# Kernel tuning notes

Hardware: AMD Instinct MI355X
Metric: run time of the kernel (lower is better)

Reference implementation:

```python
"""Hybrid decoder trunk: DEPTH layers, each with parallel head groups (Hymba-style).

Each layer computes:
  h   = RMSNorm(x)
  P   = h @ W_in   one combined projection whose columns are partitioned among
                   gMLP (u, v), Mamba-2 SSD (z, xBC, dt) and MLA (c_q, c_kv, k_rope)
  mix = concat[ gMLP chunked spatial gating (4 heads x 64),
                Mamba-2 SSD, grouped B/C, causal conv, SiLU gate (6 heads x 64),
                MLA with low-rank q/kv and decoupled rotary key (6 heads, v dim 64) ]
  x   = x + mix @ W_out
  x   = x + SquaredReLU-MLP(RMSNorm(x))
then a final RMSNorm.

Input : x (BATCH, SEQ, D_MODEL) float32 plus per-layer parameters stacked on a leading DEPTH axis.
Output: (BATCH, SEQ, D_MODEL).
"""
import math
import jax, jax.numpy as jnp
from jax import lax

D_MODEL = 1024
BATCH = 1
SEQ = 16384
DEPTH = 4

CHUNK = 128
D_MIX = D_MODEL
GMLP_HEADS = 4
GMLP_HEAD_DIM = 64
GMLP_W = GMLP_HEADS * GMLP_HEAD_DIM
SSD_HEADS = 6
SSD_HEAD_DIM = 64
SSD_W = SSD_HEADS * SSD_HEAD_DIM
SSD_GROUPS = 2
SSD_STATE = 64
SSD_CONV = 4
SSD_XBC = SSD_W + 2 * SSD_GROUPS * SSD_STATE
MLA_HEADS = 6
MLA_NOPE = 64
MLA_ROPE = 32
MLA_V = 64
MLA_W = MLA_HEADS * MLA_V
MLA_Q_RANK = 384
MLA_KV_RANK = 256
ROPE_BASE = 10000.0
D_FF = 4 * D_MODEL
EPS = 1e-6
IN_WIDTHS = (2 * GMLP_W, SSD_W, SSD_XBC, SSD_HEADS, MLA_Q_RANK, MLA_KV_RANK, MLA_ROPE)
D_IN = sum(IN_WIDTHS)


def rmsnorm(x, g):
    xf = x.astype(jnp.float32)
    var = jnp.mean(xf * xf, axis=-1, keepdims=True)
    return (xf * lax.rsqrt(var + EPS)).astype(x.dtype) * g


def split_cols(proj):
    idx, acc = [], 0
    for w in IN_WIDTHS[:-1]:
        acc += w
        idx.append(acc)
    return jnp.split(proj, idx, axis=-1)


def rope_tables(S):
    half = MLA_ROPE // 2
    pos = jnp.arange(S, dtype=jnp.float32)
    inv_freq = jnp.power(ROPE_BASE, -jnp.arange(half, dtype=jnp.float32) / half)
    ang = pos[:, None] * inv_freq[None, :]
    return jnp.cos(ang), jnp.sin(ang)


def apply_rope(x, cos, sin):
    c = cos[None, :, None, :].astype(x.dtype)
    s = sin[None, :, None, :].astype(x.dtype)
    x1, x2 = jnp.split(x, 2, axis=-1)
    return jnp.concatenate([x1 * c - x2 * s, x2 * c + x1 * s], axis=-1)


def gmlp_mixer(uv, v_norm_g, w_s, b_s):
    """Chunked spatial gating unit: u * (W_s v + b), W_s causal within 128-position chunks."""
    Bsz, S, _ = uv.shape
    nc = S // CHUNK
    uv = jax.nn.gelu(uv)
    u, v = jnp.split(uv, 2, axis=-1)
    v = rmsnorm(v, v_norm_g).reshape(Bsz, nc, CHUNK, GMLP_HEADS, GMLP_HEAD_DIM)
    causal = jnp.tril(jnp.ones((CHUNK, CHUNK), dtype=w_s.dtype))
    mixed = jnp.einsum('hts,bcshd->bcthd', w_s * causal, v)
    mixed = mixed + b_s.T[None, None, :, :, None]
    return u * mixed.reshape(Bsz, S, GMLP_W)


def causal_depthwise_conv(x, w, b):
    K, C = w.shape
    out = lax.conv_general_dilated(
        x, w[:, None, :], window_strides=(1,), padding=((K - 1, 0),),
        dimension_numbers=('NWC', 'WIO', 'NWC'), feature_group_count=C)
    return out + b


def ssd_mixer(z, xbc, dt_raw, conv_w, conv_b, dt_bias, a_log, d_skip, norm_g):
    """Mamba-2 SSD with grouped B/C, chunked (intra-chunk quadratic + inter-chunk scan)."""
    Bsz, S, _ = xbc.shape
    nc = S // CHUNK
    hpg = SSD_HEADS // SSD_GROUPS
    xbc = jax.nn.silu(causal_depthwise_conv(xbc, conv_w, conv_b))
    xs, Bm, Cm = jnp.split(xbc, [SSD_W, SSD_W + SSD_GROUPS * SSD_STATE], axis=-1)
    xs_c = xs.reshape(Bsz, nc, CHUNK, SSD_HEADS, SSD_HEAD_DIM)
    B_c = Bm.reshape(Bsz, nc, CHUNK, SSD_GROUPS, SSD_STATE)
    C_c = Cm.reshape(Bsz, nc, CHUNK, SSD_GROUPS, SSD_STATE)
    dt = jax.nn.softplus((dt_raw + dt_bias).astype(jnp.float32))
    A = -jnp.exp(a_log.astype(jnp.float32))
    dt_h = dt.reshape(Bsz, nc, CHUNK, SSD_HEADS).transpose(0, 1, 3, 2)
    a_h = jnp.cumsum(dt_h * A[None, None, :, None], axis=-1)
    causal = jnp.tril(jnp.ones((CHUNK, CHUNK), dtype=bool))
    seg = a_h[..., :, None] - a_h[..., None, :]
    decay = jnp.exp(jnp.where(causal, seg, -jnp.inf))
    cb = jnp.einsum('bctgn,bcsgn->bcgts', C_c, B_c)
    cb_h = jnp.repeat(cb, hpg, axis=2)
    w = cb_h * decay * dt_h[:, :, :, None, :]
    y_diag = jnp.einsum('bchts,bcshp->bcthp', w, xs_c)
    B_h = jnp.repeat(B_c, hpg, axis=3)
    C_h = jnp.repeat(C_c, hpg, axis=3)
    decay_to_end = jnp.exp(a_h[..., -1:] - a_h) * dt_h
    states = jnp.einsum('bchs,bcshn,bcshp->bchpn', decay_to_end, B_h, xs_c)
    chunk_decay = jnp.exp(a_h[..., -1])

    def step(h, inp):
        dec, st = inp
        return dec[:, :, None, None] * h + st, h

    h0 = jnp.zeros((Bsz, SSD_HEADS, SSD_HEAD_DIM, SSD_STATE), states.dtype)
    _, h_prev = lax.scan(step, h0, (chunk_decay.transpose(1, 0, 2), states.transpose(1, 0, 2, 3, 4)))
    h_prev = h_prev.transpose(1, 0, 2, 3, 4)
    y_off = jnp.einsum('bcthn,bchpn,bcht->bcthp', C_h, h_prev, jnp.exp(a_h))
    y = y_diag + y_off + xs_c * d_skip[:, None]
    y = y.reshape(Bsz, S, SSD_W).astype(z.dtype)
    yg = (y * jax.nn.silu(z)).reshape(Bsz, S, SSD_GROUPS, SSD_W // SSD_GROUPS)
    return rmsnorm(yg, norm_g.reshape(SSD_GROUPS, -1)).reshape(Bsz, S, SSD_W)


def causal_block_attention(q, k, v, scale):
    Bsz, S, H, Dqk = q.shape
    nq = S // CHUNK
    qb = q.reshape(Bsz, nq, CHUNK, H, Dqk).transpose(1, 0, 3, 2, 4)
    k_pos = jnp.arange(S)

    def one_block(args):
        q_blk, blk = args
        s = jnp.einsum('bhqd,bkhd->bhqk', q_blk, k).astype(jnp.float32) * scale
        q_pos = blk * CHUNK + jnp.arange(CHUNK)
        s = jnp.where(k_pos[None, :] <= q_pos[:, None], s, -jnp.inf)
        p = jax.nn.softmax(s, axis=-1).astype(v.dtype)
        return jnp.einsum('bhqk,bkhd->bqhd', p, v)

    out = lax.map(one_block, (qb, jnp.arange(nq)))
    return out.transpose(1, 0, 2, 3, 4).reshape(Bsz, S, H, v.shape[-1])


def mla_mixer(c_q, c_kv, k_rope_raw, q_norm_g, w_qb, kv_norm_g, w_kvb, cos, sin):
    """Multi-head latent attention: low-rank q and kv, decoupled shared rotary key."""
    Bsz, S, _ = c_q.shape
    q = (rmsnorm(c_q, q_norm_g) @ w_qb).reshape(Bsz, S, MLA_HEADS, MLA_NOPE + MLA_ROPE)
    kv = (rmsnorm(c_kv, kv_norm_g) @ w_kvb).reshape(Bsz, S, MLA_HEADS, MLA_NOPE + MLA_V)
    q_nope, q_rope = jnp.split(q, [MLA_NOPE], axis=-1)
    k_nope, v = jnp.split(kv, [MLA_NOPE], axis=-1)
    q_rope = apply_rope(q_rope, cos, sin)
    k_rope = apply_rope(k_rope_raw[:, :, None, :], cos, sin)
    q = jnp.concatenate([q_nope, q_rope], axis=-1)
    k = jnp.concatenate([k_nope, jnp.broadcast_to(k_rope, (Bsz, S, MLA_HEADS, MLA_ROPE))], axis=-1)
    scale = 1.0 / math.sqrt(MLA_NOPE + MLA_ROPE)
    out = causal_block_attention(q, k, v, scale)
    return out.reshape(Bsz, S, MLA_W)


def squared_relu_mlp(h, w1, w2):
    return jnp.square(jax.nn.relu(h @ w1)) @ w2


def setup_inputs(seed: int = 0) -> dict:
    key = jax.random.key(seed)
    ks = jax.random.split(key, 21)

    def nrm(k, shape, scale):
        return jax.random.normal(k, shape, jnp.float32) * scale

    def gain(k, shape):
        return 1.0 + 0.02 * jax.random.normal(k, shape, jnp.float32)

    dt0 = jnp.exp(jax.random.uniform(ks[8], (DEPTH, SSD_HEADS), jnp.float32,
                                     math.log(1e-3), math.log(1e-1)))
    dt_bias = dt0 + jnp.log(-jnp.expm1(-dt0))
    a_log = jnp.log(jax.random.uniform(ks[9], (DEPTH, SSD_HEADS), jnp.float32, 1.0, 16.0))
    return {
        "x": nrm(ks[0], (BATCH, SEQ, D_MODEL), 1.0),
        "norm_mix_g": gain(ks[1], (DEPTH, D_MODEL)),
        "w_in": nrm(ks[2], (DEPTH, D_MODEL, D_IN), D_MODEL ** -0.5),
        "gmlp_v_norm_g": gain(ks[3], (DEPTH, GMLP_W)),
        "gmlp_w_s": nrm(ks[4], (DEPTH, GMLP_HEADS, CHUNK, CHUNK), CHUNK ** -0.5),
        "gmlp_b_s": gain(ks[5], (DEPTH, GMLP_HEADS, CHUNK)),
        "ssd_conv_w": nrm(ks[6], (DEPTH, SSD_CONV, SSD_XBC), SSD_CONV ** -0.5),
        "ssd_conv_b": nrm(ks[7], (DEPTH, SSD_XBC), 0.02),
        "ssd_dt_bias": dt_bias,
        "ssd_a_log": a_log,
        "ssd_d": 1.0 + 0.1 * jax.random.normal(ks[10], (DEPTH, SSD_HEADS), jnp.float32),
        "ssd_norm_g": gain(ks[11], (DEPTH, SSD_W)),
        "mla_q_norm_g": gain(ks[12], (DEPTH, MLA_Q_RANK)),
        "mla_w_qb": nrm(ks[13], (DEPTH, MLA_Q_RANK, MLA_HEADS * (MLA_NOPE + MLA_ROPE)), MLA_Q_RANK ** -0.5),
        "mla_kv_norm_g": gain(ks[14], (DEPTH, MLA_KV_RANK)),
        "mla_w_kvb": nrm(ks[15], (DEPTH, MLA_KV_RANK, MLA_HEADS * (MLA_NOPE + MLA_V)), MLA_KV_RANK ** -0.5),
        "w_out": nrm(ks[16], (DEPTH, D_MIX, D_MODEL), D_MIX ** -0.5),
        "norm_mlp_g": gain(ks[17], (DEPTH, D_MODEL)),
        "mlp_w1": nrm(ks[18], (DEPTH, D_MODEL, D_FF), D_MODEL ** -0.5),
        "mlp_w2": nrm(ks[19], (DEPTH, D_FF, D_MODEL), D_FF ** -0.5),
        "final_norm_g": gain(ks[20], (D_MODEL,)),
    }


def reference(x, norm_mix_g, w_in, gmlp_v_norm_g, gmlp_w_s, gmlp_b_s, ssd_conv_w, ssd_conv_b,
              ssd_dt_bias, ssd_a_log, ssd_d, ssd_norm_g, mla_q_norm_g, mla_w_qb, mla_kv_norm_g,
              mla_w_kvb, w_out, norm_mlp_g, mlp_w1, mlp_w2, final_norm_g):
    S = x.shape[1]
    cos, sin = rope_tables(S)
    for l in range(DEPTH):
        h = rmsnorm(x, norm_mix_g[l])
        uv, z, xbc, dt_raw, c_q, c_kv, k_rope = split_cols(h @ w_in[l])
        y_a = gmlp_mixer(uv, gmlp_v_norm_g[l], gmlp_w_s[l], gmlp_b_s[l])
        y_b = ssd_mixer(z, xbc, dt_raw, ssd_conv_w[l], ssd_conv_b[l], ssd_dt_bias[l],
                        ssd_a_log[l], ssd_d[l], ssd_norm_g[l])
        y_c = mla_mixer(c_q, c_kv, k_rope, mla_q_norm_g[l], mla_w_qb[l], mla_kv_norm_g[l],
                        mla_w_kvb[l], cos, sin)
        mix = jnp.concatenate([y_a, y_b, y_c], axis=-1)
        x = x + mix @ w_out[l]
        x = x + squared_relu_mlp(rmsnorm(x, norm_mlp_g[l]), mlp_w1[l], mlp_w2[l])
    return rmsnorm(x, final_norm_g)
```

## Files before the change

kernel.hip:

```cpp
#include <hip/hip_runtime.h>
#include <hip/hip_cooperative_groups.h>
#include <cstdio>
#include <cstdint>
namespace cg = cooperative_groups;
namespace pg8 {
#define PG8_LAS __attribute__((address_space(3)))
typedef unsigned short bf16_t;
typedef short bf16x8 __attribute__((ext_vector_type(8)));
typedef float f32x4 __attribute__((ext_vector_type(4)));
typedef unsigned u32x4 __attribute__((ext_vector_type(4)));
constexpr int BM = 256, BK = 64, HALF = 128, HTB = HALF * BK * 2  , STAGE_BYTES = 8 * HTB, NXCD = 8, WGM = 8;

__host__ __device__ __forceinline__ int lds_byte(int r, int c) { const int st = (r >> 4) * 2 + (c >> 5), rr = r & 15, cc = c & 31, ob = rr * 64 + cc * 2; return st * 1024 + (ob ^ (((ob >> 9) & 1) << 5)); }
__host__ __device__ __forceinline__ void stage_rc(int b, int& R, int& C) { const int st = b / 1024, sb = b % 1024, swz = sb ^ (((sb >> 9) & 1) << 5); R = (st >> 1) * 16 + swz / 64; C = (st & 1) * 32 + (swz % 64) / 2; }
__host__ __device__ __forceinline__ int perm32(int rho) { const int n = rho >> 4, i = rho & 15; return 8 * (i >> 2) + 4 * n + (i & 3); }

struct Unit { int pm, pn; };
struct Gemm { const bf16_t* A; const bf16_t* Bt; int M, N, K; };

struct StaticOrder {
    int nM, nN, nwg, G, c;
    __host__ __device__ void init(int M, int N, int G_, int c_) { nM = M / BM; nN = N / BM; nwg = nM * nN; G = G_; c = c_; }
    __host__ __device__ bool next(int i, Unit& u) const {
        const long L = (long)i * G + c; if (L >= nwg) return false;
// ... 122 lines not shown
#undef PG8_LDB
#undef PG8_MMA
#undef PG8_WAIT_V
#undef PG8_WAIT_L
#undef PG8_BAR
#undef PG8_SCHED
}
}

#ifndef PG8_SP2
#define PG8_SP2 true
#endif
#ifndef PG8_ALIGN
#define PG8_ALIGN true
#endif
#define DI __device__ __forceinline__
typedef unsigned short us;
typedef short bf16x8 __attribute__((ext_vector_type(8)));
typedef short s16x4 __attribute__((ext_vector_type(4)));
typedef float f32x4 __attribute__((ext_vector_type(4)));
typedef float f32x16 __attribute__((ext_vector_type(16)));
typedef unsigned u32x4 __attribute__((ext_vector_type(4)));
typedef unsigned u32x2 __attribute__((ext_vector_type(2)));
#define MFMA32(a, b, c) __builtin_amdgcn_mfma_f32_32x32x16_bf16((a), (b), (c), 0, 0, 0)

constexpr int M = 16384, DM = 1024, NL = 4, FF = 4096, DINP = 2304, DIN = 2214;
constexpr float EPS = 1e-6f;
constexpr size_t MiB = 1u << 20;
constexpr size_t WS_CTL = 0, WS_ROPE = 1 * MiB, WS_SSQ = 3 * MiB, WS_DT = 5 * MiB, WS_ACUM = 5 * MiB + 512 * 1024, WS_DEC = 6 * MiB;
constexpr size_t WS_WIN = 8 * MiB, WS_WQB = 12 * MiB + 512 * 1024, WS_WKN = 13 * MiB + 256 * 1024, WS_WV = 13 * MiB + 512 * 1024, WS_WOUT = 14 * MiB, WS_W1 = 16 * MiB, WS_W2 = 24 * MiB;
constexpr size_t WS_XN = 32 * MiB, WS_Y = 32 * MiB  , WS_MIX = 64 * MiB, WS_H = 96 * MiB;
constexpr size_t WS_U = 96 * MiB, WS_V = 104 * MiB, WS_ZS = 112 * MiB, WS_XBC = 124 * MiB, WS_CQ = 144 * MiB, WS_CKV = 156 * MiB, WS_Q = 164 * MiB, WS_K = 182 * MiB, WS_VT = 200 * MiB, WS_CC = 212 * MiB;
constexpr size_t WS_ST = 224 * MiB, WS_SSQX = 236 * MiB, WS_WOUT2 = 238 * MiB, WS_RSTD = 240 * MiB, WS_END = 241 * MiB;
constexpr int LDS_BYTES = 147456;
constexpr float QSCALE = 0.10206207261596575f * 1.4426950408889634f;

DI float bf2f(us b) { return __uint_as_float(((unsigned)b) << 16); }
typedef __bf16 bf16x2_t __attribute__((ext_vector_type(2)));
typedef float f32x2_t __attribute__((ext_vector_type(2)));
DI unsigned pk2(float lo, float hi) { f32x2_t v = {lo, hi}; bf16x2_t b = __builtin_convertvector(v, bf16x2_t); return __builtin_bit_cast(unsigned, b); }
DI us f2bf(float f) { return (us)(pk2(f, 0.f) & 0xffffu); }
DI int crow(int i, int hf) { return (i & 3) + 8 * (i >> 2) + 4 * hf; }
DI float wave_sum(float v) {
#pragma unroll
    for (int o = 1; o < 64; o <<= 1) v += __shfl_xor(v, o);
    return v;
}
DI float gelu_tanh(float x) { const float u = 0.7978845608028654f * (x + 0.044715f * x * x * x); return x * __builtin_amdgcn_rcpf(1.f + __builtin_amdgcn_exp2f(-2.885390081777927f * u)); }
DI float silu(float x) { return x * __builtin_amdgcn_rcpf(1.f + __builtin_amdgcn_exp2f(-1.4426950408889634f * x)); }
DI float softplus(float x) { return x > 20.f ? x : log1pf(__expf(x)); }
DI int rope_src(int j) { const int g = j >> 3, w = j & 7, i = g * 4 + (w & 3); return (w < 4) ? i : 16 + i; }
#define LDS_WAIT() asm volatile("s_waitcnt lgkmcnt(0)" ::: "memory")

DI void mm32(f32x16& acc, const us* A, int lda, const us* B, int ldb, int ksteps, int lane) {
    const int r = lane & 31, hf = lane >> 5;
    const us* ap = A + r * lda + 8 * hf; const us* bp = B + r * ldb + 8 * hf;
    for (int ks = 0; ks < ksteps; ++ks) { const bf16x8 a = *(const bf16x8*)(ap + 16 * ks); const bf16x8 b = *(const bf16x8*)(bp + 16 * ks); acc = MFMA32(a, b, acc); }
}

struct Params { const float* in[21]; float* out; unsigned char* ws; };

template <int MODE> DI int src_col(int r) {
    if (MODE == 0) return r;
    if (MODE == 1) { if (r < 1536) return r; if (r < 2176) return r + 6; if (r < 2208) return 2182 + rope_src(r - 2176); if (r < 2214) return 1536 + (r - 2208); return -1; }
    if (MODE == 2) { if (r >= 576) return -1; const int hd = r / 96, w = r % 96; return w < 64 ? r : hd * 96 + 64 + rope_src(w - 64); }
    if (MODE == 3) { if (r >= 384) return -1; return (r >> 6) * 128 + (r & 63); }
    if (r >= 384) return -1; return (r >> 6) * 128 + 64 + (r & 63);
}
template <int MODE> DI void tr_item(const float* __restrict__ W, int K, int Nsrc, us* WT, const float* gk, float* scr, int item, int nblk, int lane) {
    asm volatile("" : "+v"(lane));
    const int kb = item / nblk, nb = item % nblk, k0 = 64 * kb, n0 = 32 * nb;
    const int sc = src_col<MODE>(n0 + (lane & 31));
#pragma unroll 8
    for (int i = 0; i < 32; ++i) { const int kk = 2 * i + (lane >> 5); float v = sc >= 0 ? W[(size_t)(k0 + kk) * Nsrc + sc] : 0.f; if (gk) v *= gk[k0 + kk]; scr[kk * 33 + (lane & 31)] = v; }
    LDS_WAIT();
    const int c = lane & 7;
#pragma unroll
    for (int j = 0; j < 4; ++j) { const int n = (lane >> 3) + 8 * j; const float* s = scr + (8 * c) * 33 + n;
        u32x4 o; o.x = pk2(s[0 * 33], s[1 * 33]); o.y = pk2(s[2 * 33], s[3 * 33]); o.z = pk2(s[4 * 33], s[5 * 33]); o.w = pk2(s[6 * 33], s[7 * 33]);
        *(u32x4*)(WT + (size_t)(n0 + n) * K + k0 + 8 * c) = o; }
    LDS_WAIT();
}

DI void norm_rows_bf16(const float* x, const float* g, us* XN, int gw, int NGW, int lane) {
    asm volatile("" : "+v"(lane));
    f32x4 gv[4];
#pragma unroll
    for (int j = 0; j < 4; ++j) gv[j] = *(const f32x4*)(g + 4 * lane + 256 * j);
    for (int m = gw; m < M; m += NGW) {
        const f32x4* xr = (const f32x4*)(x + (size_t)m * DM) + lane;
        f32x4 v[4]; float s = 0.f;
#pragma unroll
        for (int j = 0; j < 4; ++j) { v[j] = xr[64 * j]; s += (v[j].x * v[j].x + v[j].y * v[j].y) + (v[j].z * v[j].z + v[j].w * v[j].w); }
        const float rstd = rsqrtf(wave_sum(s) * (1.f / DM) + EPS);
        u32x2* o = (u32x2*)(XN + (size_t)m * DM) + lane;
#pragma unroll
        for (int j = 0; j < 4; ++j) { u32x2 w; w.x = pk2(v[j].x * rstd * gv[j].x, v[j].y * rstd * gv[j].y); w.y = pk2(v[j].z * rstd * gv[j].z, v[j].w * rstd * gv[j].w); o[64 * j] = w; }
    }
}
DI void x_to_bf16_ssq(const float* x, us* XB, float* SSQX, int gw, int NGW, int lane) {
    asm volatile("" : "+v"(lane));
    for (int m = gw; m < M; m += NGW) {
        const f32x4* xr = (const f32x4*)(x + (size_t)m * DM) + lane;
        f32x4 v[4]; float s = 0.f;
#pragma unroll
        for (int j = 0; j < 4; ++j) { v[j] = xr[64 * j]; s += (v[j].x * v[j].x + v[j].y * v[j].y) + (v[j].z * v[j].z + v[j].w * v[j].w); }
        s = wave_sum(s);
        u32x2* o = (u32x2*)(XB + (size_t)m * DM) + lane;
#pragma unroll
        for (int j = 0; j < 4; ++j) { u32x2 w; w.x = pk2(v[j].x, v[j].y); w.y = pk2(v[j].z, v[j].w); o[64 * j] = w; }
        if (lane < 32) SSQX[m * 32 + lane] = lane == 0 ? s : 0.f;
    }
}
DI void norm_rows_out(const us* xb, float* out, const float* g, int gw, int NGW, int lane) {
    asm volatile("" : "+v"(lane));
    f32x4 gv[4];
#pragma unroll
    for (int j = 0; j < 4; ++j) gv[j] = *(const f32x4*)(g + 4 * lane + 256 * j);
    for (int m = gw; m < M; m += NGW) {
        const u32x2* xr = (const u32x2*)(xb + (size_t)m * DM) + lane;
        f32x4 v[4]; float s = 0.f;
#pragma unroll
        for (int j = 0; j < 4; ++j) { const u32x2 w = xr[64 * j]; v[j] = (f32x4){__uint_as_float(w.x << 16), __uint_as_float(w.x & 0xffff0000u), __uint_as_float(w.y << 16), __uint_as_float(w.y & 0xffff0000u)};
            s += (v[j].x * v[j].x + v[j].y * v[j].y) + (v[j].z * v[j].z + v[j].w * v[j].w); }
        const float rstd = rsqrtf(wave_sum(s) * (1.f / DM) + EPS);
        f32x4* o = (f32x4*)(out + (size_t)m * DM) + lane;
#pragma unroll
        for (int j = 0; j < 4; ++j) o[64 * j] = v[j] * rstd * gv[j];
    }
}

using pg8::Unit;
DI void st_bf16x8(us* p, f32x4 a, f32x4 b) { u32x4 w; w.x = pk2(a[0], a[1]); w.y = pk2(a[2], a[3]); w.z = pk2(b[0], b[1]); w.w = pk2(b[2], b[3]); *(u32x4*)p = w; }
DI float sq8(f32x4 a, f32x4 b) { return (a[0] * a[0] + a[1] * a[1]) + (a[2] * a[2] + a[3] * a[3]) + (b[0] * b[0] + b[1] * b[1]) + (b[2] * b[2] + b[3] * b[3]); }

DI float rstd_x(const float* SSQX, int row) {
    const f32x4* p = (const f32x4*)(SSQX + (size_t)row * 32); f32x4 s = p[0];
#pragma unroll
    for (int j = 1; j < 8; ++j) s += p[j];
    return rsqrtf(((s[0] + s[1]) + (s[2] + s[3])) * (1.f / DM) + EPS);
}
DI void prep_rstd(const pg8::StaticOrder& S, const float* SSQX, float* RSTD) {
    int tid = threadIdx.x; asm volatile("" : "+v"(tid));
    Unit u;
    for (int i = 0; S.next(i, u); ++i) {
        const int row = u.pm * 256 + (tid >> 1);
        const f32x4* p = (const f32x4*)(SSQX + (size_t)row * 32 + (tid & 1) * 16);
        const f32x4 s = (p[0] + p[1]) + (p[2] + p[3]);
        float t = (s[0] + s[1]) + (s[2] + s[3]); t += __shfl_xor(t, 1);
        if ((tid & 1) == 0) RSTD[row] = rsqrtf(t * (1.f / DM) + EPS);
    }
    asm volatile("s_waitcnt vmcnt(0)" ::: "memory");
    __syncthreads();
}
struct EpiIn {
    static constexpr bool PERM = true, AFTER_DRAIN = false;
    unsigned char* ws;
    DI void operator()(const f32x4 (&acc)[2][2][4][2], const Unit& u, int wr, int wc, int fr, int fq) const {
        asm volatile("" : "+v"(fr), "+v"(fq));
        us* U = (us*)(ws + WS_U); us* V = (us*)(ws + WS_V); us* ZS = (us*)(ws + WS_ZS); us* XBC = (us*)(ws + WS_XBC); us* CQ = (us*)(ws + WS_CQ); us* CKV = (us*)(ws + WS_CKV); us* K = (us*)(ws + WS_K);
        float* SSQ = (float*)(ws + WS_SSQ); float* DT = (float*)(ws + WS_DT); const float* rope = (const float*)(ws + WS_ROPE);
        float rxa[2][4];
#pragma unroll
        for (int ai = 0; ai < 2; ++ai)
#pragma unroll
            for (int m = 0; m < 4; ++m) rxa[ai][m] = ((const float*)(ws + WS_RSTD))[u.pm * 256 + ai * 128 + wr * 64 + m * 16 + fr];
// ... 166 lines not shown
            }
    }
};
DI void ld16bf(const us* p, float* o) {
    const u32x4 a = *(const u32x4*)p, b = *(const u32x4*)(p + 8);
    const unsigned w[8] = {a.x, a.y, a.z, a.w, b.x, b.y, b.z, b.w};
#pragma unroll
    for (int j = 0; j < 8; ++j) { o[2 * j] = __uint_as_float(w[j] << 16); o[2 * j + 1] = __uint_as_float(w[j] & 0xffff0000u); }
}
DI void conv16(const us* XBC, int row, int col, const float* cw, const float* cb, float* o) {
#pragma unroll
    for (int j = 0; j < 16; ++j) o[j] = cb[col + j];
#pragma unroll
    for (int k = 0; k < 4; ++k) {
        const int r = row - 3 + k;
        if (r >= 0) { float x[16]; ld16bf(XBC + (size_t)r * 640 + col, x);
#pragma unroll
            for (int j = 0; j < 16; ++j) o[j] += cw[k * 640 + col + j] * x[j]; }
    }
#pragma unroll
    for (int j = 0; j < 16; ++j) o[j] = silu(o[j]);
}
DI void st16bf(us* p, const float* o) {
    u32x4 a, b; a.x = pk2(o[0], o[1]); a.y = pk2(o[2], o[3]); a.z = pk2(o[4], o[5]); a.w = pk2(o[6], o[7]); b.x = pk2(o[8], o[9]); b.y = pk2(o[10], o[11]); b.z = pk2(o[12], o[13]); b.w = pk2(o[14], o[15]);
    *(u32x4*)p = a; *(u32x4*)(p + 8) = b;
}

struct ConvIn { u32x2 v[7]; f32x4 w[4]; f32x4 b; };
DI void conv4x4_load(ConvIn& ci, const us* XBC, int row0, int col, const float* cw, const float* cb) {
#pragma unroll
    for (int r7 = 0; r7 < 7; ++r7) { const int rr = row0 - 3 + r7; ci.v[r7] = (u32x2){0u, 0u}; if (rr >= 0) ci.v[r7] = *(const u32x2*)(XBC + (size_t)rr * 640 + col); }
#pragma unroll
    for (int k = 0; k < 4; ++k) ci.w[k] = *(const f32x4*)(cw + k * 640 + col);
    ci.b = *(const f32x4*)(cb + col);
}
DI void conv4x4_compute(const ConvIn& ci, float (&o)[4][4]) {
    float x[7][4];
#pragma unroll
    for (int r7 = 0; r7 < 7; ++r7) { const u32x2 v = ci.v[r7];
        x[r7][0] = __uint_as_float(v.x << 16); x[r7][1] = __uint_as_float(v.x & 0xffff0000u); x[r7][2] = __uint_as_float(v.y << 16); x[r7][3] = __uint_as_float(v.y & 0xffff0000u); }
#pragma unroll
    for (int tt = 0; tt < 4; ++tt)
#pragma unroll
        for (int j = 0; j < 4; ++j) o[tt][j] = silu(ci.b[j] + (ci.w[0][j] * x[tt][j] + ci.w[1][j] * x[tt + 1][j]) + (ci.w[2][j] * x[tt + 2][j] + ci.w[3][j] * x[tt + 3][j]));
}
DI void conv4x4(const us* XBC, int row0, int col, const float* cw, const float* cb, float (&o)[4][4]) { ConvIn ci; conv4x4_load(ci, XBC, row0, col, cw, cb); conv4x4_compute(ci, o); }
DI u32x2 pk4(float a, float b, float c, float d) { u32x2 r; r.x = pk2(a, b); r.y = pk2(c, d); return r; }
DI void ssd_item(unsigned char* smem, int c, int g, const us* XBC, const float* DT, const float* cw, const float* cb, const float* dt_bias, const float* a_log, const float* d_skip,
                 us* Y, float* ST, float* ACUM, float* DEC, us* CC) {
    us* Cs = (us*)smem; us* Bs = (us*)(smem + 18432); us* BT = (us*)(smem + 36864); us* XT = (us*)(smem + 54272); us* XS = (us*)(smem + 71680); us* Wm = (us*)(smem + 89088);
    float* av = (float*)(smem + 123904); float* dtv = (float*)(smem + 125440);
    int tid_l = threadIdx.x; asm volatile("" : "+v"(tid_l));
    const int tid = tid_l, wave = tid >> 6, lane = tid & 63, hf = lane >> 5;
    const int t0 = (tid >> 4) * 4, cc = (tid & 15) * 4, row0 = c * 128 + t0;
    if (wave < 3) {
        const int h = 3 * g + wave; const float A = -__expf(a_log[h]), bias = dt_bias[h];
        const int s0 = 2 * lane, s1 = s0 + 1;
        const float dt0 = softplus(DT[(c * 128 + s0) * 8 + h] + bias), dt1 = softplus(DT[(c * 128 + s1) * 8 + h] + bias);
        const float x0 = dt0 * A, x1 = x0 + dt1 * A;
        float incl = x1;
#pragma unroll
        for (int o = 1; o < 64; o <<= 1) { const float y = __shfl_up(incl, o); if (lane >= o) incl += y; }
        const float excl = incl - x1;
        av[wave * 128 + s0] = excl + x0; av[wave * 128 + s1] = excl + x1; dtv[wave * 128 + s0] = dt0; dtv[wave * 128 + s1] = dt1;
        ACUM[(c * 128 + s0) * 8 + h] = excl + x0; ACUM[(c * 128 + s1) * 8 + h] = excl + x1;
        if (lane == 63) DEC[c * 8 + h] = __expf(incl);
    }
    {
        float o[4][4];
        conv4x4(XBC, row0, 384 + 64 * g + cc, cw, cb, o);
#pragma unroll
        for (int tt = 0; tt < 4; ++tt) *(u32x2*)(Bs + (t0 + tt) * 72 + cc) = pk4(o[tt][0], o[tt][1], o[tt][2], o[tt][3]);
#pragma unroll
        for (int j = 0; j < 4; ++j) *(u32x2*)(BT + (cc + j) * 136 + t0) = pk4(o[0][j], o[1][j], o[2][j], o[3][j]);
        conv4x4(XBC, row0, 512 + 64 * g + cc, cw, cb, o);
#pragma unroll
        for (int tt = 0; tt < 4; ++tt) { const u32x2 v = pk4(o[tt][0], o[tt][1], o[tt][2], o[tt][3]); *(u32x2*)(Cs + (t0 + tt) * 72 + cc) = v; *(u32x2*)(CC + (size_t)(row0 + tt) * 128 + 64 * g + cc) = v; }
    }
    __syncthreads();
    const int tb = wave >> 1, sb0 = 2 * (wave & 1);
    f32x16 cbm[2];
#pragma unroll
    for (int i = 0; i < 16; ++i) { cbm[0][i] = 0.f; cbm[1][i] = 0.f; }
    const int tbu = __builtin_amdgcn_readfirstlane(tb), sbu = __builtin_amdgcn_readfirstlane(sb0);
    if (sbu <= tbu) mm32(cbm[0], Cs + tb * 32 * 72, 72, Bs + sb0 * 32 * 72, 72, 4, lane);
    if (sbu + 1 <= tbu) mm32(cbm[1], Cs + tb * 32 * 72, 72, Bs + (sb0 + 1) * 32 * 72, 72, 4, lane);
#pragma unroll 1
    for (int hh = 0; hh < 3; ++hh) {
        const int h = 3 * g + hh;
        {
            float o[4][4];
            conv4x4(XBC, row0, 64 * h + cc, cw, cb, o);
            float dte[4];
#pragma unroll
            for (int tt = 0; tt < 4; ++tt) dte[tt] = __expf(av[hh * 128 + 127] - av[hh * 128 + t0 + tt]) * dtv[hh * 128 + t0 + tt];
#pragma unroll
            for (int j = 0; j < 4; ++j) { *(u32x2*)(XT + (cc + j) * 136 + t0) = pk4(o[0][j], o[1][j], o[2][j], o[3][j]);
                *(u32x2*)(XS + (cc + j) * 136 + t0) = pk4(o[0][j] * dte[0], o[1][j] * dte[1], o[2][j] * dte[2], o[3][j] * dte[3]); }
        }
#pragma unroll
        for (int blk = 0; blk < 2; ++blk) {
            if (sbu + blk > tbu) continue;
            const int s = (sb0 + blk) * 32 + (lane & 31); const float as = av[hh * 128 + s], dts = dtv[hh * 128 + s];
#pragma unroll
            for (int i = 0; i < 16; ++i) { const int t_ = tb * 32 + crow(i, hf);
                float w = cbm[blk][i] * __builtin_amdgcn_exp2f(fminf(av[hh * 128 + t_] - as, 0.f) * 1.4426950408889634f) * dts;
                w = (s <= t_) ? w : 0.f;
                Wm[t_ * 136 + s] = f2bf(w); }
        }
        __syncthreads();
        {
            const int pb = wave & 1; f32x16 acc;
#pragma unroll
            for (int i = 0; i < 16; ++i) acc[i] = 0.f;
            mm32(acc, Wm + tb * 32 * 136, 136, XT + pb * 32 * 136, 136, 2 * (tbu + 1), lane);
            const int p = pb * 32 + (lane & 31); const float dsk = d_skip[h];
#pragma unroll
            for (int i = 0; i < 16; ++i) { const int t_ = tb * 32 + crow(i, hf); Y[(size_t)(c * 128 + t_) * 384 + h * 64 + p] = f2bf(acc[i] + bf2f(XT[p * 136 + t_]) * dsk); }
        }
        if (wave < 4) {
            const int pb = wave >> 1, nb = wave & 1; f32x16 acc;
#pragma unroll
            for (int i = 0; i < 16; ++i) acc[i] = 0.f;
            mm32(acc, XS + pb * 32 * 136, 136, BT + nb * 32 * 136, 136, 8, lane);
            const int n = nb * 32 + (lane & 31);
#pragma unroll
            for (int i = 0; i < 16; ++i) { const int p_ = pb * 32 + crow(i, hf); ST[((size_t)(c * 6 + h) * 64 + p_) * 64 + n] = acc[i]; }
        }
        __syncthreads();
    }
}

DI void gmlp_item(unsigned char* smem, int c, int h, const us* U, const us* V, const float* SSQ, const float* gv, const float* w_s, const float* b_s, us* mix) {
    us* Ws = (us*)smem; us* VTs = (us*)(smem + 34816);
    int tid_l = threadIdx.x; asm volatile("" : "+v"(tid_l));
    const int tid = tid_l, wave = tid >> 6, lane = tid & 63, hf = lane >> 5;
    const int t = tid >> 2, cq = (tid & 3) * 16, row = c * 128 + t;
    {
        const f32x4 a = *(const f32x4*)(SSQ + row * 32), b = *(const f32x4*)(SSQ + row * 32 + 4);
        const float rstd = rsqrtf((((a[0] + a[1]) + (a[2] + a[3])) + ((b[0] + b[1]) + (b[2] + b[3]))) * (1.f / 256.f) + EPS);
        float x[16]; ld16bf(V + (size_t)row * 256 + 64 * h + cq, x);
#pragma unroll
        for (int j = 0; j < 16; ++j) VTs[(cq + j) * 136 + t] = f2bf(x[j] * rstd * gv[64 * h + cq + j]);
        const int s0 = (tid & 3) * 32; const float* wr = w_s + ((size_t)h * 128 + t) * 128 + s0;
#pragma unroll
        for (int q = 0; q < 4; ++q) {
            const f32x4 w0 = *(const f32x4*)(wr + 8 * q), w1 = *(const f32x4*)(wr + 8 * q + 4); f32x4 m0, m1;
#pragma unroll
            for (int e = 0; e < 4; ++e) { m0[e] = (s0 + 8 * q + e <= t) ? w0[e] : 0.f; m1[e] = (s0 + 8 * q + 4 + e <= t) ? w1[e] : 0.f; }
            st_bf16x8(Ws + t * 136 + s0 + 8 * q, m0, m1);
        }
    }
    const int tb = wave >> 1, db = wave & 1, d = db * 32 + (lane & 31);
    float uv[16], bv[16];
#pragma unroll
    for (int i = 0; i < 16; ++i) { const int t_ = tb * 32 + crow(i, hf); uv[i] = bf2f(U[((size_t)c * 128 + t_) * 256 + 64 * h + d]); bv[i] = b_s[h * 128 + t_]; }
    __syncthreads();
    {
        f32x16 acc;
#pragma unroll
        for (int i = 0; i < 16; ++i) acc[i] = 0.f;
        mm32(acc, Ws + tb * 32 * 136, 136, VTs + db * 32 * 136, 136, 2 * (__builtin_amdgcn_readfirstlane(tb) + 1), lane);
#pragma unroll
        for (int i = 0; i < 16; ++i) { const int t_ = tb * 32 + crow(i, hf); const size_t r_ = (size_t)c * 128 + t_;
            mix[r_ * DM + 64 * h + d] = f2bf((acc[i] + bv[i]) * uv[i]); }
    }
    __syncthreads();
}

DI void ssd_final_item(unsigned char* smem, int c, int g, const us* CC, const float* ST, const us* Y, const float* ACUM, const us* ZS, const float* ng, us* mix) {
    us* Cs = (us*)smem; us* HP = (us*)(smem + 18432); float* YG = (float*)(smem + 27648);
    int tid_l = threadIdx.x; asm volatile("" : "+v"(tid_l));
    const int tid = tid_l, wave = tid >> 6, lane = tid & 63, hf = lane >> 5;
    const int t = tid >> 2, cq = (tid & 3) * 16;
    const int hp_p = tid >> 3, hp_n0 = (tid & 7) * 8;
    const int tb = wave >> 1, pb = wave & 1, p = pb * 32 + (lane & 31);
    f32x4 h0, h1;
    { const float* src = ST + ((size_t)(c * 6 + 3 * g) * 64 + hp_p) * 64 + hp_n0; h0 = *(const f32x4*)src; h1 = *(const f32x4*)(src + 4); }
    { const us* src = CC + (size_t)(c * 128 + t) * 128 + 64 * g + cq; *(u32x4*)(Cs + t * 72 + cq) = *(const u32x4*)src; *(u32x4*)(Cs + t * 72 + cq + 8) = *(const u32x4*)(src + 8); }
#pragma unroll 1
    for (int hh = 0; hh < 3; ++hh) {
        const int h = 3 * g + hh;
        st_bf16x8(HP + hp_p * 72 + hp_n0, h0, h1);
        if (hh < 2) { const float* src = ST + ((size_t)(c * 6 + h + 1) * 64 + hp_p) * 64 + hp_n0; h0 = *(const f32x4*)src; h1 = *(const f32x4*)(src + 4); }
        float yv[16], av[16], zv[16];
#pragma unroll
        for (int i = 0; i < 16; ++i) { const size_t r_ = (size_t)c * 128 + tb * 32 + crow(i, hf);
            yv[i] = bf2f(Y[r_ * 384 + h * 64 + p]); av[i] = ACUM[r_ * 8 + h]; zv[i] = bf2f(ZS[r_ * 384 + h * 64 + p]); }
        __syncthreads();
        {
            f32x16 acc;
#pragma unroll
            for (int i = 0; i < 16; ++i) acc[i] = 0.f;
            mm32(acc, Cs + tb * 32 * 72, 72, HP + pb * 32 * 72, 72, 4, lane);
#pragma unroll
            for (int i = 0; i < 16; ++i) { const int t_ = tb * 32 + crow(i, hf);
                YG[t_ * 196 + hh * 64 + p] = (yv[i] + __expf(av[i]) * acc[i]) * zv[i]; }
        }
        __syncthreads();
    }
    {
        const int part = tid & 3; const float* yr = YG + t * 196 + part * 48; float v[48]; float ss = 0.f;
#pragma unroll
        for (int q = 0; q < 12; ++q) { const f32x4 a = *(const f32x4*)(yr + 4 * q); v[4 * q] = a[0]; v[4 * q + 1] = a[1]; v[4 * q + 2] = a[2]; v[4 * q + 3] = a[3]; ss += (a[0] * a[0] + a[1] * a[1]) + (a[2] * a[2] + a[3] * a[3]); }
        ss += __shfl_xor(ss, 1); ss += __shfl_xor(ss, 2);
        const float rstd = rsqrtf(ss * (1.f / 192.f) + EPS);
        const float* gp = ng + 192 * g + part * 48; us* dst = mix + (size_t)(c * 128 + t) * DM + 256 + 192 * g + part * 48;
#pragma unroll
        for (int q = 0; q < 6; ++q) { f32x4 a, b;
#pragma unroll
            for (int e = 0; e < 4; ++e) { a[e] = v[8 * q + e] * rstd * gp[8 * q + e]; b[e] = v[8 * q + 4 + e] * rstd * gp[8 * q + 4 + e]; }
            st_bf16x8(dst + 8 * q, a, b); }
    }
    __syncthreads();
}

constexpr int ATT_NQB = 64, ATT_ITEMS = 960;
DI int att_slot(int h, int qb, int kc) { const int g = qb >> 4, b = qb & 15; const int base = (g == 1) ? 2 * b : (g == 2) ? 32 + 3 * b : 80 + 4 * b; return h * 144 + base + kc; }
DI size_t att_slot_off(int slot) { return (size_t)slot * 16384; }
DI void att_decode(int u, int& h, int& qb, int& kc) {
    if (u < 576) { h = u % 6; const int v = u / 6;
        if (v < 16) { qb = 16 + v; kc = 0; } else if (v < 48) { const int w = v - 16; qb = 32 + (w >> 1); kc = w & 1; } else { const int w = v - 48; qb = 48 + w / 3; kc = w % 3; }
    } else { const int d = u - 576; h = d % 6; const int e = d / 6, q = e & 3; qb = 16 * q + 15 - (e >> 2); kc = q; }
}
constexpr int AT_KB = 64 * 208, AT_VB = 64 * 144;
DI void attn_unit(unsigned char* smem, const us* Q, const us* K, const us* VT, us* mix, us* PO, float* PML, int h, int qb, int kc) {
    int tid_l = threadIdx.x; asm volatile("" : "+v"(tid_l));
    const int tid = tid_l, wave = tid >> 6, lane = tid & 63, r = lane & 31, hf = lane >> 5;
    const int q0 = qb * 256 + wave * 32, qrow = q0 + r;
    bf16x8 qf[6];
#pragma unroll
    for (int ks = 0; ks < 6; ++ks) qf[ks] = *(const bf16x8*)(Q + ((size_t)h * M + qrow) * 96 + 16 * ks + 8 * hf);
    f32x16 o0, o1;
#pragma unroll
    for (int i = 0; i < 16; ++i) { o0[i] = 0.f; o1[i] = 0.f; }
    float mrun = -1e30f, lrun = 0.f;
    const int t0 = 64 * kc, tend = (64 * (kc + 1) < 4 * (qb + 1)) ? 64 * (kc + 1) : 4 * (qb + 1), ntiles = tend - t0, tg = __builtin_amdgcn_readfirstlane(q0 >> 6);
    const bool masked = tg < tend; const int tlw = (masked ? tg : tend - 1) - t0;
    const int id1 = 512 + (tid & 255);
    const int kg0 = tid * 8, kl0 = (tid / 12) * 104 + (tid % 12) * 8, kg1 = id1 * 8, kl1 = (id1 / 12) * 104 + (id1 % 12) * 8;
    const int vl0 = (tid >> 3) * 72 + ((tid & 7) >> 1) * 16 + (tid & 1) * 4;
    const us* Kg = K + (size_t)h * M * 96; const us* Vg = VT + (size_t)(h * 64 + (tid >> 3)) * M + (tid & 7) * 8;
    us* Kb0 = (us*)smem; us* Kb1 = (us*)(smem + AT_KB); us* Vb0 = (us*)(smem + 2 * AT_KB); us* Vb1 = (us*)(smem + 2 * AT_KB + AT_VB);
    u32x4 ka0, ka1, va, kb0, kb1, vb;
#define AT_LDK(R0, R1, t) do { const size_t kn_ = (size_t)(t0 + ((t) < ntiles ? (t) : ntiles - 1)) * 64; R0 = *(const u32x4*)(Kg + kn_ * 96 + kg0); R1 = *(const u32x4*)(Kg + kn_ * 96 + kg1); } while (0)
// ... 136 lines not shown
#define XB_XGEN(j)  (2304 + 64 * (j))
#define XB_TOP      3328
#define XB_TOPGEN   3392
#define XCD_BAR_WORDS 3456
#define XB_SPIN_CAP (1u << 18)

__device__ __forceinline__ unsigned xb_ld(unsigned* p)              { return __hip_atomic_load(p, __ATOMIC_RELAXED, __HIP_MEMORY_SCOPE_AGENT); }
__device__ __forceinline__ unsigned xb_add(unsigned* p, unsigned v) { return __hip_atomic_fetch_add(p, v, __ATOMIC_RELAXED, __HIP_MEMORY_SCOPE_AGENT); }
__device__ __forceinline__ unsigned xb_xcc_id() { return (unsigned)__builtin_amdgcn_s_getreg((3 << 11) | 20) & 0xFu; }
#define XB_SPIN(cond, bar) do { unsigned _sp = 0; while (cond) { __builtin_amdgcn_s_sleep(1); \
    if ((++_sp & 255u) == 0u) { if (xb_ld(&(bar)[XB_TMO])) break; if (_sp > XB_SPIN_CAP) { atomicAdd(&(bar)[XB_TMO], 1u); break; } } } } while (0)

struct XcdBarrier {
    unsigned* bar; unsigned x;
    volatile LAS unsigned* st;
};

__device__ __forceinline__ XcdBarrier xcd_barrier_post(unsigned* bar, volatile LAS unsigned* st) {
    XcdBarrier b; b.bar = bar; b.x = xb_xcc_id(); b.st = st;
    if (threadIdx.x == 0) (void)xb_add(&bar[XB_XCNT(b.x)], 1u);
    return b;
}
__device__ __forceinline__ void xcd_barrier_complete(unsigned* bar, unsigned x, unsigned& nloc, unsigned& nx) {
    const unsigned G = gridDim.x * gridDim.y * gridDim.z;
    unsigned sum, cnt, mine, sp = 0u;
    for (;;) {
        sum = 0u; cnt = 0u; mine = 0u;
#pragma unroll
        for (unsigned j = 0; j < 16; ++j) { const unsigned c = xb_ld(&bar[XB_XCNT(j)]); sum += c; cnt += (c > 0u) ? 1u : 0u; mine = (j == x) ? c : mine; }
        if (sum == G) break;
        __builtin_amdgcn_s_sleep(1);
        if ((++sp & 255u) == 0u) { if (xb_ld(&bar[XB_TMO])) break; if (sp > XB_SPIN_CAP) { atomicAdd(&bar[XB_TMO], 1u); break; } }
    }
    nloc = mine > 0u ? mine : 1u; nx = cnt > 0u ? cnt : 1u;
}

__device__ __forceinline__ void xcd_barrier(const XcdBarrier& b) {
    asm volatile("s_waitcnt vmcnt(0)" ::: "memory");
    __syncthreads();
    if (threadIdx.x == 0) {
        unsigned* bar = b.bar;
        __builtin_amdgcn_s_waitcnt(0);
        unsigned nloc = b.st[0], nx = b.st[1];
        if (nloc == 0u) { xcd_barrier_complete(bar, b.x, nloc, nx); b.st[0] = nloc; b.st[1] = nx; }
        const unsigned old = xb_add(&bar[XB_XSUB(b.x)], 1u);
        const unsigned gen = old / nloc;
        if (old + 1u == (gen + 1u) * nloc) {
            __builtin_amdgcn_fence(__ATOMIC_RELEASE, "agent");
            asm volatile("s_waitcnt vmcnt(0)" ::: "memory");
            const unsigned og = xb_add(&bar[XB_TOP], 1u);
            const unsigned tg = og / nx;
            if (og + 1u == (tg + 1u) * nx) xb_add(&bar[XB_TOPGEN], 1u);
            else XB_SPIN(xb_ld(&bar[XB_TOPGEN]) == tg, bar);
            __builtin_amdgcn_fence(__ATOMIC_ACQUIRE, "agent");
            xb_add(&bar[XB_XGEN(b.x)], 1u);
            asm volatile("s_waitcnt vmcnt(0)" ::: "memory");
        } else {
            XB_SPIN(xb_ld(&bar[XB_XGEN(b.x)]) == gen, bar);
            __builtin_amdgcn_fence(__ATOMIC_ACQUIRE, "agent");
            asm volatile("s_waitcnt vmcnt(0)" ::: "memory");
        }
    }
    __syncthreads();
}
constexpr int NTHR = 512;
#define XB_ST_OFF 131136
#define GSYNC() do { XcdBarrier xb_; xb_.bar = (unsigned*)(WSP + WS_CTL) + 1024; xb_.x = xb_xcc_id(); xb_.st = (volatile LAS unsigned*)(glds + XB_ST_OFF); xcd_barrier(xb_); } while (0)
#define INP(i) ((const float*)ldp_g(lds, (i), gbase))
#define OUTP ((float*)ldp_g(lds, 21, gbase))
#define WSP ((unsigned char*)ldp_g(lds, 22, gbase))

DI void conv_list_a(unsigned char* lds, const unsigned char* gbase, unsigned char* ws, int l, int wo_buf, int w0, int nw, int wave, int lane) {
    float* scr = (float*)(lds + wave * 8448);
    const float* w_in = INP(2) + (size_t)l * DM * DIN; const float* w_qb = INP(13) + (size_t)l * 384 * 576; const float* w_kvb = INP(15) + (size_t)l * 256 * 768; const float* w_out = INP(16) + (size_t)l * DM * DM;
    const float* g1 = INP(1) + l * DM; const float* gq = INP(12) + l * 384; const float* gkv = INP(14) + l * 256;
    us* Win_t = (us*)(ws + WS_WIN); us* Wqb_t = (us*)(ws + WS_WQB); us* Wkn_t = (us*)(ws + WS_WKN); us* Wv_t = (us*)(ws + WS_WV); us* Wout_t = (us*)(ws + (wo_buf ? WS_WOUT2 : WS_WOUT));
    constexpr int I_IN = 16 * 72, I_QB = 6 * 24, I_KN = 4 * 16, I_V = 4 * 16, I_OUT = 16 * 32, NIT = I_IN + I_QB + I_KN + I_V + I_OUT;
    for (int it = w0; it < NIT; it += nw) {
        int r = it;
        if (r < I_IN) { tr_item<1>(w_in, DM, DIN, Win_t, g1, scr, r, 72, lane); continue; } r -= I_IN;
        if (r < I_QB) { tr_item<2>(w_qb, 384, 576, Wqb_t, gq, scr, r, 24, lane); continue; } r -= I_QB;
        if (r < I_KN) { tr_item<3>(w_kvb, 256, 768, Wkn_t, gkv, scr, r, 16, lane); continue; } r -= I_KN;
        if (r < I_V) { tr_item<4>(w_kvb, 256, 768, Wv_t, gkv, scr, r, 16, lane); continue; } r -= I_V;
        tr_item<0>(w_out, DM, DM, Wout_t, nullptr, scr, r, 32, lane);
    }
}
DI void conv_list_b(unsigned char* lds, const unsigned char* gbase, unsigned char* ws, int l, int w0, int nw, int wave, int lane) {
    float* scr = (float*)(lds + wave * 8448);
    const float* w1 = INP(18) + (size_t)l * DM * FF; const float* w2 = INP(19) + (size_t)l * FF * DM; const float* g2 = INP(17) + l * DM;
    us* W1_t = (us*)(ws + WS_W1); us* W2_t = (us*)(ws + WS_W2);
    constexpr int I_1 = 16 * 128, I_2 = 64 * 32;
    for (int it = w0; it < I_1 + I_2; it += nw) {
        if (it < I_1) tr_item<0>(w1, DM, FF, W1_t, g2, scr, it, 128, lane);
        else tr_item<0>(w2, FF, DM, W2_t, nullptr, scr, it - I_1, 32, lane);
    }
}

__global__ void __launch_bounds__(NTHR, 2) fwd_megakernel(Params p) {
    extern __shared__ __attribute__((aligned(16))) unsigned char lds[];
    const int tid = threadIdx.x, lane = tid & 63, wave = __builtin_amdgcn_readfirstlane(tid >> 6);
    const int G = gridDim.x, bid = blockIdx.x, gw = bid * 8 + wave, NGW = G * 8;
    {
        unsigned long long* tab = (unsigned long long*)(lds + 131328);
        if (tid == 0) {
#pragma unroll
            for (int i = 0; i < 21; ++i) tab[i] = (unsigned long long)p.in[i];
            tab[21] = (unsigned long long)p.out; tab[22] = (unsigned long long)p.ws;
        }
        if (tid < 2) ((volatile unsigned*)(lds + XB_ST_OFF))[tid] = 0u;
        __syncthreads();
    }
    PG8_LAS unsigned char* glds = (PG8_LAS unsigned char*)lds;
    const unsigned char* gbase = p.ws;
    (void)xcd_barrier_post((unsigned*)(WSP + WS_CTL) + 1024, (volatile LAS unsigned*)(glds + XB_ST_OFF));

    {
        unsigned char* ws = WSP; float* ROPE = (float*)(ws + WS_ROPE);
        for (int idx = bid * NTHR + tid; idx < M * 16; idx += G * NTHR) {
            const int pos = idx >> 4, i = idx & 15;
            const float inv_freq = powf(10000.0f, -(float)i / 16.0f);
            const float ang = (float)pos * inv_freq;
            const double rev = (double)ang * 0.15915494309189535;
            const float fr = (float)(rev - rint(rev));
            ROPE[2 * idx] = __builtin_amdgcn_cosf(fr); ROPE[2 * idx + 1] = __builtin_amdgcn_sinf(fr);
        }
        conv_list_a(lds, gbase, ws, 0, 0, gw, NGW, wave, lane);
        x_to_bf16_ssq(INP(0), (us*)(ws + WS_XN), (float*)(ws + WS_SSQX), gw, NGW, lane);
    }
    if (gridDim.x == 0x7fffffffu) cg::this_grid().sync();
    GSYNC();

#pragma unroll 1
    for (int l = 0; l < NL; ++l) {
        {
            unsigned char* ws = WSP;
            pg8::Gemm g{(us*)(ws + WS_XN), (us*)(ws + WS_WIN), M, DINP, DM}; pg8::StaticOrder S; S.init(M, DINP, G, bid);
            EpiIn E{ws};
            prep_rstd(S, (const float*)(ws + WS_SSQX), (float*)(ws + WS_RSTD));
            pg8::gemm_phase<EpiIn, pg8::StaticOrder, true, true>(glds, g, S, E);
            __syncthreads();
            if (G > 64) { if (bid >= 64) conv_list_b(lds, gbase, ws, l, (bid - 64) * 8 + wave, (G - 64) * 8, wave, lane); }
            else conv_list_b(lds, gbase, ws, l, gw, NGW, wave, lane);
        }
        GSYNC();
        {
            unsigned char* ws = WSP;
            us* CQ = (us*)(ws + WS_CQ); us* CKV = (us*)(ws + WS_CKV); us* Q = (us*)(ws + WS_Q); us* K = (us*)(ws + WS_K); us* VT = (us*)(ws + WS_VT);
            float* SSQ = (float*)(ws + WS_SSQ); float* ROPE = (float*)(ws + WS_ROPE);
            { pg8::Gemm g{CQ, (us*)(ws + WS_WQB), M, 768, 384}; pg8::StaticOrder S; S.init(M, 768, G, bid); EpiQ E{Q, SSQ, ROPE}; pg8::gemm_phase<EpiQ, pg8::StaticOrder, true, true>(glds, g, S, E); }
            __syncthreads();
            { pg8::Gemm g{CKV, (us*)(ws + WS_WKN), M, 512, 256}; pg8::StaticOrder S; S.init(M, 512, G, (bid + 64) % G); EpiKn E{K, SSQ}; pg8::gemm_phase<EpiKn, pg8::StaticOrder, true, true>(glds, g, S, E); }
            __syncthreads();
            { pg8::Gemm g{(us*)(ws + WS_WV), CKV, 512, M, 256}; pg8::StaticOrder S; S.init(512, M, G, (bid + 192) % G); EpiVt E{VT, SSQ}; pg8::gemm_phase<EpiVt, pg8::StaticOrder, true, true>(glds, g, S, E); }
            __syncthreads();
            const float* cw = INP(6) + (size_t)l * 4 * 640; const float* cb = INP(7) + l * 640;
            for (int it = bid; it < 256; it += G)
                ssd_item(lds, it >> 1, it & 1, (us*)(ws + WS_XBC), (float*)(ws + WS_DT), cw, cb, INP(8) + l * 6, INP(9) + l * 6, INP(10) + l * 6,
                         (us*)OUTP  , (float*)(ws + WS_ST), (float*)(ws + WS_ACUM), (float*)(ws + WS_DEC), (us*)(ws + WS_CC));
            for (int it = bid; it < 512; it += G)
                gmlp_item(lds, it >> 2, it & 3, (us*)(ws + WS_U), (us*)(ws + WS_V), SSQ, INP(3) + l * 256, INP(4) + (size_t)l * 4 * 128 * 128, INP(5) + l * 4 * 128, (us*)(ws + WS_MIX));
        }
        GSYNC();
        {
            unsigned char* ws = WSP;
            float* ST = (float*)(ws + WS_ST); const float* DEC = (const float*)(ws + WS_DEC);
            int tl = threadIdx.x; asm volatile("" : "+v"(tl)); const int idx = bid * NTHR + tl;
            if (idx < 6 * 4096) {
                const int h = idx >> 12, pn = idx & 4095; float hs = 0.f;
#pragma unroll 1
                for (int c0 = 0; c0 < 128; c0 += 16) {
                    float tmp[16], dc[16];
#pragma unroll
                    for (int j = 0; j < 16; ++j) { tmp[j] = ST[((size_t)(c0 + j) * 6 + h) * 4096 + pn]; dc[j] = DEC[(c0 + j) * 8 + h]; }
#pragma unroll
                    for (int j = 0; j < 16; ++j) { ST[((size_t)(c0 + j) * 6 + h) * 4096 + pn] = hs; hs = dc[j] * hs + tmp[j]; }
                }
            }
// ... 73 lines not shown
```

Before: 3.698 ms.

## Vectorize weight transpose loads and drop causal block-skipping in SSD/gMLP matmuls

Adds a transpose routine for the unpermuted weight matrices (w_out, w1, w2) that reads each row with 16-byte float4 loads instead of scalar strided loads before packing to bf16. It also removes the causal upper-triangle skipping in the SSD and gMLP chunk matmuls, so every wave runs the full K extent and relies on the masking already present. This gives uniform control flow but computes redundant MFMA work on blocks above the diagonal.

```diff
diff --git a/kernel.hip b/kernel.hip
--- a/kernel.hip
+++ b/kernel.hip
@@ -228,6 +228,24 @@
     LDS_WAIT();
 }
 
+DI void tr_item_v4(const float* __restrict__ W, int K, int N, us* WT, const float* gk, float* scr, int item, int nblk, int lane) {
+    asm volatile("" : "+v"(lane));
+    const int kb = item / nblk, nb = item % nblk, k0 = 64 * kb, n0 = 32 * nb, kr = lane >> 3, n4 = 4 * (lane & 7);
+    f32x4 v[8];
+#pragma unroll
+    for (int j = 0; j < 8; ++j) v[j] = *(const f32x4*)(W + (size_t)(k0 + 8 * j + kr) * N + n0 + n4);
+#pragma unroll
+    for (int j = 0; j < 8; ++j) { const int kk = 8 * j + kr; const float gsc = gk ? gk[k0 + kk] : 1.f;
+        scr[kk * 33 + n4] = v[j][0] * gsc; scr[kk * 33 + n4 + 1] = v[j][1] * gsc; scr[kk * 33 + n4 + 2] = v[j][2] * gsc; scr[kk * 33 + n4 + 3] = v[j][3] * gsc; }
+    LDS_WAIT();
+    const int c = lane & 7;
+#pragma unroll
+    for (int j = 0; j < 4; ++j) { const int n = (lane >> 3) + 8 * j; const float* s = scr + (8 * c) * 33 + n;
+        u32x4 o; o.x = pk2(s[0 * 33], s[1 * 33]); o.y = pk2(s[2 * 33], s[3 * 33]); o.z = pk2(s[4 * 33], s[5 * 33]); o.w = pk2(s[6 * 33], s[7 * 33]);
+        *(u32x4*)(WT + (size_t)(n0 + n) * K + k0 + 8 * c) = o; }
+    LDS_WAIT();
+}
+
 DI void norm_rows_bf16(const float* x, const float* g, us* XN, int gw, int NGW, int lane) {
     asm volatile("" : "+v"(lane));
     f32x4 gv[4];
@@ -560,9 +578,8 @@
     f32x16 cbm[2];
 #pragma unroll
     for (int i = 0; i < 16; ++i) { cbm[0][i] = 0.f; cbm[1][i] = 0.f; }
-    const int tbu = __builtin_amdgcn_readfirstlane(tb), sbu = __builtin_amdgcn_readfirstlane(sb0);
-    if (sbu <= tbu) mm32(cbm[0], Cs + tb * 32 * 72, 72, Bs + sb0 * 32 * 72, 72, 4, lane);
-    if (sbu + 1 <= tbu) mm32(cbm[1], Cs + tb * 32 * 72, 72, Bs + (sb0 + 1) * 32 * 72, 72, 4, lane);
+    mm32(cbm[0], Cs + tb * 32 * 72, 72, Bs + sb0 * 32 * 72, 72, 4, lane);
+    mm32(cbm[1], Cs + tb * 32 * 72, 72, Bs + (sb0 + 1) * 32 * 72, 72, 4, lane);
 #pragma unroll 1
     for (int hh = 0; hh < 3; ++hh) {
         const int h = 3 * g + hh;
@@ -578,7 +595,6 @@
         }
 #pragma unroll
         for (int blk = 0; blk < 2; ++blk) {
-            if (sbu + blk > tbu) continue;
             const int s = (sb0 + blk) * 32 + (lane & 31); const float as = av[hh * 128 + s], dts = dtv[hh * 128 + s];
 #pragma unroll
             for (int i = 0; i < 16; ++i) { const int t_ = tb * 32 + crow(i, hf);
@@ -591,7 +607,7 @@
             const int pb = wave & 1; f32x16 acc;
 #pragma unroll
             for (int i = 0; i < 16; ++i) acc[i] = 0.f;
-            mm32(acc, Wm + tb * 32 * 136, 136, XT + pb * 32 * 136, 136, 2 * (tbu + 1), lane);
+            mm32(acc, Wm + tb * 32 * 136, 136, XT + pb * 32 * 136, 136, 8, lane);
             const int p = pb * 32 + (lane & 31); const float dsk = d_skip[h];
 #pragma unroll
             for (int i = 0; i < 16; ++i) { const int t_ = tb * 32 + crow(i, hf); Y[(size_t)(c * 128 + t_) * 384 + h * 64 + p] = f2bf(acc[i] + bf2f(XT[p * 136 + t_]) * dsk); }
@@ -638,7 +654,7 @@
         f32x16 acc;
 #pragma unroll
         for (int i = 0; i < 16; ++i) acc[i] = 0.f;
-        mm32(acc, Ws + tb * 32 * 136, 136, VTs + db * 32 * 136, 136, 2 * (__builtin_amdgcn_readfirstlane(tb) + 1), lane);
+        mm32(acc, Ws + tb * 32 * 136, 136, VTs + db * 32 * 136, 136, 8, lane);
 #pragma unroll
         for (int i = 0; i < 16; ++i) { const int t_ = tb * 32 + crow(i, hf); const size_t r_ = (size_t)c * 128 + t_;
             mix[r_ * DM + 64 * h + d] = f2bf((acc[i] + bv[i]) * uv[i]); }
@@ -941,7 +957,7 @@
         if (r < I_QB) { tr_item<2>(w_qb, 384, 576, Wqb_t, gq, scr, r, 24, lane); continue; } r -= I_QB;
         if (r < I_KN) { tr_item<3>(w_kvb, 256, 768, Wkn_t, gkv, scr, r, 16, lane); continue; } r -= I_KN;
         if (r < I_V) { tr_item<4>(w_kvb, 256, 768, Wv_t, gkv, scr, r, 16, lane); continue; } r -= I_V;
-        tr_item<0>(w_out, DM, DM, Wout_t, nullptr, scr, r, 32, lane);
+        tr_item_v4(w_out, DM, DM, Wout_t, nullptr, scr, r, 32, lane);
     }
 }
 DI void conv_list_b(unsigned char* lds, const unsigned char* gbase, unsigned char* ws, int l, int w0, int nw, int wave, int lane) {
@@ -950,8 +966,8 @@
     us* W1_t = (us*)(ws + WS_W1); us* W2_t = (us*)(ws + WS_W2);
     constexpr int I_1 = 16 * 128, I_2 = 64 * 32;
     for (int it = w0; it < I_1 + I_2; it += nw) {
-        if (it < I_1) tr_item<0>(w1, DM, FF, W1_t, g2, scr, it, 128, lane);
-        else tr_item<0>(w2, FF, DM, W2_t, nullptr, scr, it - I_1, 32, lane);
+        if (it < I_1) tr_item_v4(w1, DM, FF, W1_t, g2, scr, it, 128, lane);
+        else tr_item_v4(w2, FF, DM, W2_t, nullptr, scr, it - I_1, 32, lane);
     }
 }
 
```

Result: no change. 3.627 ms (-1.9%).
